# Performance work log

Measured on AMD Instinct MI355X. Metric: run time of the kernel, lower is better.

The kernel has to match this reference:

```python
"""One layer of a bidirectional hybrid encoder trunk.

Layer (sandwich RMSNorm around every sub-layer, macaron half-step FFNs):
  x = x + 1/2 * post1(SwiGLU_1(pre1(x)))
  u = pre_mix(x)
  [c_q | c_kv | k_rope_raw | x_pool | gate_logits] = u @ W_in   (one combined input projection)
  y_attn = MLA(c_q, c_kv, k_rope_raw) @ W_o_attn                 (latent attention, decoupled rotary key)
  y_pool = MultiScalePool(x_pool) @ W_o_pool                      (windows 2/4/8/16, centred, minus token)
  g_attn, g_pool = sigmoid(gate_logits)                           (per-channel gates from the input)
  x = x + post_mix(((g_attn * y_attn) + (g_pool * y_pool)) @ W_out)
  x = x + 1/2 * post2(SwiGLU_2(pre2(x)))
  x = final_norm(x)

Inputs: x (BATCH, SEQ, D_MODEL) float32, positions (BATCH, SEQ) int32, per-layer weights with a
leading DEPTH axis. Output: (BATCH, SEQ, D_MODEL).
"""
import math
import jax, jax.numpy as jnp
from jax import lax

D_MODEL = 1024
BATCH = 8
SEQ = 2048
DEPTH = 1

N_HEADS = 8
QK_NOPE_DIM = 128
QK_ROPE_DIM = 64
V_HEAD_DIM = 128
Q_LORA_RANK = 384
KV_LORA_RANK = 256
ROPE_THETA = 10000.0
Q_BLOCK = 128
POOL_WINDOWS = (2, 4, 8, 16)
POOL_GROUP = 128
POOL_WIDTH = POOL_GROUP * len(POOL_WINDOWS)
D_FF = 2816
MACARON_WEIGHT = 0.5
N_BRANCHES = 2
NORM_EPS = 1e-6
IN_OFFSETS = [
    Q_LORA_RANK,
    Q_LORA_RANK + KV_LORA_RANK,
    Q_LORA_RANK + KV_LORA_RANK + QK_ROPE_DIM,
    Q_LORA_RANK + KV_LORA_RANK + QK_ROPE_DIM + POOL_WIDTH,
]
IN_WIDTH = Q_LORA_RANK + KV_LORA_RANK + QK_ROPE_DIM + POOL_WIDTH + N_BRANCHES * D_MODEL


def _rmsnorm(x, g):
    xf = x.astype(jnp.float32)
    y = xf * lax.rsqrt(jnp.mean(xf * xf, axis=-1, keepdims=True) + NORM_EPS)
    return (y * g.astype(jnp.float32)).astype(x.dtype)


def _swiglu(x, w_gate, w_up, w_down):
    return (jax.nn.silu(x @ w_gate) * (x @ w_up)) @ w_down


def _rope(x, cos, sin):
    half = x.shape[-1] // 2
    x1, x2 = x[..., :half], x[..., half:]
    return jnp.concatenate([x1 * cos - x2 * sin, x2 * cos + x1 * sin], axis=-1)


def _mla(c_q, c_kv, k_r, positions, q_a_norm_g, w_uq, kv_a_norm_g, w_uk, w_uv):
    b, s, _ = c_q.shape
    q = (_rmsnorm(c_q, q_a_norm_g) @ w_uq).reshape(b, s, N_HEADS, QK_NOPE_DIM + QK_ROPE_DIM)
    q_nope, q_rope = q[..., :QK_NOPE_DIM], q[..., QK_NOPE_DIM:]
    c_kv = _rmsnorm(c_kv, kv_a_norm_g)
    k_nope = (c_kv @ w_uk).reshape(b, s, N_HEADS, QK_NOPE_DIM)
    v = (c_kv @ w_uv).reshape(b, s, N_HEADS, V_HEAD_DIM)
    inv_freq = ROPE_THETA ** (-jnp.arange(0, QK_ROPE_DIM, 2, dtype=jnp.float32) / QK_ROPE_DIM)
    ang = positions.astype(jnp.float32)[..., None] * inv_freq
    cos = jnp.cos(ang).astype(c_q.dtype)
    sin = jnp.sin(ang).astype(c_q.dtype)
    k_rope = _rope(k_r, cos, sin)
    q_rope = _rope(q_rope, cos[:, :, None, :], sin[:, :, None, :])
    scale = 1.0 / math.sqrt(QK_NOPE_DIM + QK_ROPE_DIM)
    nb = s // Q_BLOCK

    def to_blocks(t):
        return t.reshape(b, nb, Q_BLOCK, *t.shape[2:]).swapaxes(0, 1)

    def attend(qs):
        qn, qr = qs
        logits = (jnp.einsum('bqhd,bkhd->bhqk', qn, k_nope)
                  + jnp.einsum('bqhd,bkd->bhqk', qr, k_rope))
        p = jax.nn.softmax(logits.astype(jnp.float32) * scale, axis=-1).astype(v.dtype)
        return jnp.einsum('bhqk,bkhd->bqhd', p, v)

    o = lax.map(attend, (to_blocks(q_nope), to_blocks(q_rope)))
    return o.swapaxes(0, 1).reshape(b, s, N_HEADS * V_HEAD_DIM)


def _centred_mean(xg, window):
    s = xg.shape[1]
    xf = xg.astype(jnp.float32)
    csum = jnp.concatenate([jnp.zeros_like(xf[:, :1]), jnp.cumsum(xf, axis=1)], axis=1)
    left = window // 2
    right = window - 1 - left
    t = jnp.arange(s)
    lo = jnp.clip(t - left, 0, s)
    hi = jnp.clip(t + right + 1, 0, s)
    total = jnp.take(csum, hi, axis=1) - jnp.take(csum, lo, axis=1)
    count = (hi - lo).astype(jnp.float32)
    return (total / count[None, :, None]).astype(xg.dtype)


def _pool_mixer(xp, pool_w, pool_scale):
    groups = []
    for gi, w in enumerate(POOL_WINDOWS):
        xg = xp[..., gi * POOL_GROUP:(gi + 1) * POOL_GROUP]
        groups.append(_centred_mean(xg, w) - xg)
    d = jnp.stack(groups, axis=2)
    y = jnp.einsum('bsgc,gcd->bsgd', d, pool_w)
    return y.reshape(xp.shape[0], xp.shape[1], POOL_WIDTH) * pool_scale


def setup_inputs(seed: int = 0) -> dict:
    key = jax.random.key(seed)
    ks = list(jax.random.split(key, 32))

    def dense(k, shape, fan_in):
        return jax.random.normal(k, shape, jnp.float32) * (fan_in ** -0.5)

    def gain(k, shape):
        return 1.0 + 0.05 * jax.random.normal(k, shape, jnp.float32)

    L = DEPTH
    return {
        "x": jax.random.normal(ks[0], (BATCH, SEQ, D_MODEL), jnp.float32),
        "positions": jnp.broadcast_to(jnp.arange(SEQ, dtype=jnp.int32), (BATCH, SEQ)),
        "ffn1_pre_g": gain(ks[1], (L, D_MODEL)),
        "ffn1_w_gate": dense(ks[2], (L, D_MODEL, D_FF), D_MODEL),
        "ffn1_w_up": dense(ks[3], (L, D_MODEL, D_FF), D_MODEL),
        "ffn1_w_down": dense(ks[4], (L, D_FF, D_MODEL), D_FF),
        "ffn1_post_g": gain(ks[5], (L, D_MODEL)),
        "mix_pre_g": gain(ks[6], (L, D_MODEL)),
        "w_in": dense(ks[7], (L, D_MODEL, IN_WIDTH), D_MODEL),
        "q_a_norm_g": gain(ks[8], (L, Q_LORA_RANK)),
        "w_uq": dense(ks[9], (L, Q_LORA_RANK, N_HEADS * (QK_NOPE_DIM + QK_ROPE_DIM)), Q_LORA_RANK),
        "kv_a_norm_g": gain(ks[10], (L, KV_LORA_RANK)),
        "w_uk": dense(ks[11], (L, KV_LORA_RANK, N_HEADS * QK_NOPE_DIM), KV_LORA_RANK),
        "w_uv": dense(ks[12], (L, KV_LORA_RANK, N_HEADS * V_HEAD_DIM), KV_LORA_RANK),
        "w_o_attn": dense(ks[13], (L, N_HEADS * V_HEAD_DIM, D_MODEL), N_HEADS * V_HEAD_DIM),
        "pool_w": dense(ks[14], (L, len(POOL_WINDOWS), POOL_GROUP, POOL_GROUP), POOL_GROUP),
        "pool_scale": gain(ks[15], (L, POOL_WIDTH)),
        "w_o_pool": dense(ks[16], (L, POOL_WIDTH, D_MODEL), POOL_WIDTH),
        "w_out": dense(ks[17], (L, D_MODEL, D_MODEL), D_MODEL),
        "mix_post_g": gain(ks[18], (L, D_MODEL)),
        "ffn2_pre_g": gain(ks[19], (L, D_MODEL)),
        "ffn2_w_gate": dense(ks[20], (L, D_MODEL, D_FF), D_MODEL),
        "ffn2_w_up": dense(ks[21], (L, D_MODEL, D_FF), D_MODEL),
        "ffn2_w_down": dense(ks[22], (L, D_FF, D_MODEL), D_FF),
        "ffn2_post_g": gain(ks[23], (L, D_MODEL)),
        "final_g": gain(ks[24], (L, D_MODEL)),
    }


def reference(x, positions, ffn1_pre_g, ffn1_w_gate, ffn1_w_up, ffn1_w_down, ffn1_post_g,
              mix_pre_g, w_in, q_a_norm_g, w_uq, kv_a_norm_g, w_uk, w_uv, w_o_attn,
              pool_w, pool_scale, w_o_pool, w_out, mix_post_g,
              ffn2_pre_g, ffn2_w_gate, ffn2_w_up, ffn2_w_down, ffn2_post_g, final_g):
    for l in range(DEPTH):
        f1 = _swiglu(_rmsnorm(x, ffn1_pre_g[l]), ffn1_w_gate[l], ffn1_w_up[l], ffn1_w_down[l])
        x = x + MACARON_WEIGHT * _rmsnorm(f1, ffn1_post_g[l])

        u = _rmsnorm(x, mix_pre_g[l])
        z = u @ w_in[l]
        c_q, c_kv, k_r, x_pool, gate_logits = jnp.split(z, IN_OFFSETS, axis=-1)
        y_attn = _mla(c_q, c_kv, k_r, positions, q_a_norm_g[l], w_uq[l],
                      kv_a_norm_g[l], w_uk[l], w_uv[l]) @ w_o_attn[l]
        y_pool = _pool_mixer(x_pool, pool_w[l], pool_scale[l]) @ w_o_pool[l]
        g_attn, g_pool = jnp.split(jax.nn.sigmoid(gate_logits), N_BRANCHES, axis=-1)
        mixed = (g_attn * y_attn + g_pool * y_pool) @ w_out[l]
        x = x + _rmsnorm(mixed, mix_post_g[l])

        f2 = _swiglu(_rmsnorm(x, ffn2_pre_g[l]), ffn2_w_gate[l], ffn2_w_up[l], ffn2_w_down[l])
        x = x + MACARON_WEIGHT * _rmsnorm(f2, ffn2_post_g[l])

        x = _rmsnorm(x, final_g[l])
    return x
```

## Files before the change

### kernel.hip

```cpp
#include <hip/hip_runtime.h>
#include <hip/hip_cooperative_groups.h>
#include <cstdio>
#include <cmath>
#include <cstdint>
namespace cg = cooperative_groups;

#define LAS __attribute__((address_space(3)))
typedef unsigned short bf16_t;
typedef short bf16x8 __attribute__((ext_vector_type(8)));
typedef short s16x4 __attribute__((ext_vector_type(4)));
typedef float f32x2 __attribute__((ext_vector_type(2)));
typedef float f32x4 __attribute__((ext_vector_type(4)));
typedef float f32x16 __attribute__((ext_vector_type(16)));
typedef unsigned u32x4 __attribute__((ext_vector_type(4)));
typedef unsigned u32x2 __attribute__((ext_vector_type(2)));

constexpr int DM = 1024, NB = 8, SEQ = 2048, M = NB * SEQ, NH = 8, QL = 384, KVL = 256, DFF = 2816, INW = 3264;
constexpr float EPS = 1e-6f;
constexpr int NTHREADS = 512, NWAVES = 8;
constexpr int LDS_STAGE = 131072, LDS_BYTES = LDS_STAGE + 16;

constexpr size_t MiB = 1048576;
constexpr size_t OFF_WGU = 0;
constexpr size_t OFF_WD = OFF_WGU + (size_t)5632 * 1024 * 2;
constexpr size_t OFF_WIN = OFF_WD + (size_t)1024 * 2816 * 2;
constexpr size_t OFF_WUQ = OFF_WIN + (size_t)3328 * 1024 * 2;
constexpr size_t OFF_WUKV = OFF_WUQ + (size_t)1536 * 384 * 2;
constexpr size_t OFF_WOA = OFF_WUKV + (size_t)2048 * 256 * 2;
constexpr size_t OFF_WP = OFF_WOA + (size_t)1024 * 1024 * 2;
constexpr size_t OFF_WOUT = OFF_WP + (size_t)1024 * 512 * 2;
constexpr size_t OFF_XN = OFF_WOUT + (size_t)1024 * 1024 * 2;
constexpr size_t OFF_R = OFF_XN + 32 * MiB;
constexpr size_t OFF_F = OFF_R;
constexpr size_t OFF_ZF = OFF_R;
constexpr size_t OFF_KV = OFF_R;
constexpr size_t OFF_H = OFF_R + 64 * MiB;
constexpr size_t OFF_O = OFF_R + 64 * MiB;
constexpr size_t OFF_CQN = OFF_R + 80 * MiB;
constexpr size_t OFF_CKVN = OFF_R + 92 * MiB;
constexpr size_t OFF_TAB = OFF_R + 100 * MiB;
constexpr size_t OFF_Q = OFF_R + 104 * MiB;
constexpr size_t OFF_KR = OFF_R + 152 * MiB;
constexpr size_t OFF_G = OFF_R + 96 * MiB;
constexpr size_t OFF_DP = OFF_R + 176 * MiB;
constexpr size_t WS_END = OFF_R + 192 * MiB;
static_assert(WS_END + 16384 <= 256 * MiB, "workspace");

struct Params {
    const float* x; const int* pos;
    const float *f1_pre, *f1_wg, *f1_wu, *f1_wd, *f1_post;
    const float *mix_pre, *w_in, *qa_g, *w_uq, *kva_g, *w_uk, *w_uv, *w_oa, *pool_w, *pool_scale, *w_op, *w_out, *mix_post;
    const float *f2_pre, *f2_wg, *f2_wu, *f2_wd, *f2_post, *final_g;
    float* out; unsigned char* ws;
    float inv_freq[32];
};

typedef __bf16 bf16x2_t __attribute__((ext_vector_type(2)));
__device__ __forceinline__ unsigned cvt_pk_bf16(float lo, float hi) { const f32x2 v = {lo, hi}; const bf16x2_t r = __builtin_convertvector(v, bf16x2_t); return __builtin_bit_cast(unsigned, r); }
__device__ __forceinline__ float bf_lo(unsigned w) { return __uint_as_float(w << 16); }
__device__ __forceinline__ float bf_hi(unsigned w) { return __uint_as_float(w & 0xffff0000u); }
__device__ __forceinline__ float sigmoidf_fast(float z) { return __builtin_amdgcn_rcpf(1.f + __builtin_amdgcn_exp2f(-1.4426950408889634f * z)); }
__device__ __forceinline__ int fresh_tid() { int t = threadIdx.x; asm volatile("" : "+v"(t)); return t; }
__device__ __forceinline__ float wave_sum(float v) {
#pragma unroll
    for (int o = 1; o < 64; o <<= 1) v += __shfl_xor(v, o);
    return v;
}

namespace pg8 {
// ... 62 lines not shown
        const char* nA = has_next ? (const char*)g.A + (size_t)nxt.pm * tstep : cA; const char* nB = has_next ? (const char*)g.Bt + (size_t)nxt.pn * tstep : cB;
        for (int t = 0; t < nt; t += 2) {
            const bool last = (t == nt - 2);
            const char* a1 = cA + (size_t)(t + 1) * kstep;
            const char* a2 = last ? nA : cA + (size_t)(t + 2) * kstep; const char* b2 = last ? nB : cB + (size_t)(t + 2) * kstep;
            const char* a3 = a2 + kstep; const char* b3 = b2 + kstep;
            PG8_LDB(B0, 0, 0); PG8_SCHED; PG8_LDA(At, 0, 0); PG8_STAGE(PG8_SA(1, 1), a1 + hstep, voffA);
            PG8_WAIT_L(8); PG8_BAR; PG8_WAIT_L(0); PG8_MMA(0, 0, At, B0); PG8_BAR; PG8_SCHED;
            PG8_LDB(B1, 0, 1); PG8_STAGE(PG8_SB(0, 0), b2, voffB);
            PG8_BAR; PG8_WAIT_L(0); PG8_MMA(0, 1, At, B1); PG8_BAR;
            PG8_LDA(At, 0, 1); PG8_STAGE(PG8_SA(0, 0), a2, voffA);
            PG8_BAR; PG8_WAIT_L(0); PG8_MMA(1, 0, At, B0); PG8_BAR; PG8_SCHED;
            PG8_STAGE(PG8_SB(0, 1), b2 + hstep, voffB);
            PG8_WAIT_V(6); PG8_BAR; PG8_MMA(1, 1, At, B1); PG8_BAR;
            PG8_LDB(B0, 1, 0); PG8_SCHED; PG8_LDA(At, 1, 0); PG8_STAGE(PG8_SA(0, 1), a2 + hstep, voffA);
            PG8_WAIT_L(8); PG8_BAR; PG8_WAIT_L(0); PG8_MMA(0, 0, At, B0); PG8_BAR; PG8_SCHED;
            PG8_LDB(B1, 1, 1); PG8_STAGE(PG8_SB(1, 0), b3, voffB);
            PG8_BAR; PG8_WAIT_L(0); PG8_MMA(0, 1, At, B1); PG8_BAR;
            PG8_LDA(At, 1, 1); PG8_STAGE(PG8_SA(1, 0), a3, voffA);
            PG8_BAR; PG8_WAIT_L(0); PG8_MMA(1, 0, At, B0); PG8_BAR; PG8_SCHED;
            PG8_STAGE(PG8_SB(1, 1), b3 + hstep, voffB);
            PG8_WAIT_V(6); PG8_BAR; PG8_MMA(1, 1, At, B1); PG8_BAR;
        }
        { const int t2 = fresh_tid(); E(acc, cur, wr, wc, t2 & 15, (t2 >> 4) & 3); }
        if (!has_next) break;
#pragma unroll
        for (int a = 0; a < 2; ++a)
#pragma unroll
            for (int b = 0; b < 2; ++b)
#pragma unroll
                for (int m = 0; m < 4; ++m)
#pragma unroll
                    for (int n = 0; n < 2; ++n) acc[a][b][m][n] = (f32x4){0.f, 0.f, 0.f, 0.f};
        cur = nxt; cA = nA; cB = nB; ++ui;
    }
    PG8_WAIT_V(0);
    if (wr == 0) PG8_BAR;
    PG8_BAR;
#undef PG8_SA
#undef PG8_SB
#undef PG8_STAGE
#undef PG8_LDA
#undef PG8_LDB
#undef PG8_MMA
#undef PG8_WAIT_V
#undef PG8_WAIT_L
#undef PG8_BAR
#undef PG8_SCHED
}

typedef f32x4 Acc[2][2][4][2];
struct EpiF32 {
    static constexpr bool PERM = false;
    float* C; int ldc;
    __device__ __forceinline__ void operator()(const Acc& acc, const Unit& u, int wr, int wc, int fr, int fq) const {
        const int row0 = u.pm * BM + wr * 64 + fr, col0 = u.pn * BM + wc * 32 + 4 * fq;
#pragma unroll
        for (int ai = 0; ai < 2; ++ai)
#pragma unroll
            for (int m = 0; m < 4; ++m) { float* rowp = C + (size_t)(row0 + ai * HALF + m * 16) * ldc + col0;
#pragma unroll
                for (int bj = 0; bj < 2; ++bj)
#pragma unroll
                    for (int n = 0; n < 2; ++n) *(f32x4*)(rowp + bj * HALF + n * 16) = acc[ai][bj][m][n]; }
    }
};
struct EpiBf16 {
    static constexpr bool PERM = true;
    bf16_t* O; int ldc;
    __device__ __forceinline__ void operator()(const Acc& acc, const Unit& u, int wr, int wc, int fr, int fq) const {
        const int row0 = u.pm * BM + wr * 64 + fr, col0 = u.pn * BM + wc * 32 + 8 * fq;
#pragma unroll
        for (int ai = 0; ai < 2; ++ai)
#pragma unroll
            for (int m = 0; m < 4; ++m) { bf16_t* rowp = O + (size_t)(row0 + ai * HALF + m * 16) * ldc + col0;
#pragma unroll
                for (int bj = 0; bj < 2; ++bj) { const f32x4 v0 = acc[ai][bj][m][0], v1 = acc[ai][bj][m][1];
                    u32x4 w; w.x = cvt_pk_bf16(v0[0], v0[1]); w.y = cvt_pk_bf16(v0[2], v0[3]); w.z = cvt_pk_bf16(v1[0], v1[1]); w.w = cvt_pk_bf16(v1[2], v1[3]);
                    *(u32x4*)(rowp + bj * HALF) = w; } }
    }
};
struct EpiSwiGLU {
    static constexpr bool PERM = true;
    bf16_t* H;
    __device__ __forceinline__ void operator()(const Acc& acc, const Unit& u, int wr, int wc, int fr, int fq) const {
        const int row0 = u.pm * BM + wr * 64 + fr, col0 = u.pn * HALF + wc * 32 + 8 * fq;
#pragma unroll
        for (int ai = 0; ai < 2; ++ai)
#pragma unroll
            for (int m = 0; m < 4; ++m) { bf16_t* rowp = H + (size_t)(row0 + ai * HALF + m * 16) * DFF + col0;
                float h[8];
#pragma unroll
                for (int n = 0; n < 2; ++n)
#pragma unroll
                    for (int j = 0; j < 4; ++j) { const float gt = acc[ai][0][m][n][j], up = acc[ai][1][m][n][j]; h[n * 4 + j] = gt * sigmoidf_fast(gt) * up; }
                u32x4 w; w.x = cvt_pk_bf16(h[0], h[1]); w.y = cvt_pk_bf16(h[2], h[3]); w.z = cvt_pk_bf16(h[4], h[5]); w.w = cvt_pk_bf16(h[6], h[7]);
                *(u32x4*)rowp = w; }
    }
};
struct EpiGate {
    static constexpr bool PERM = true;
    bf16_t* G;
    __device__ __forceinline__ void operator()(const Acc& acc, const Unit& u, int wr, int wc, int fr, int fq) const {
        const int row0 = u.pm * BM + wr * 64 + fr, col0 = u.pn * BM + wc * 32 + 8 * fq;
#pragma unroll
        for (int ai = 0; ai < 2; ++ai)
#pragma unroll
            for (int m = 0; m < 4; ++m) { bf16_t* rowp = G + (size_t)(row0 + ai * HALF + m * 16) * 2048 + col0;
#pragma unroll
                for (int bj = 0; bj < 2; ++bj) { const f32x4 v0 = acc[ai][bj][m][0], v1 = acc[ai][bj][m][1];
                    u32x4 w; w.x = cvt_pk_bf16(sigmoidf_fast(v0[0]), sigmoidf_fast(v0[1])); w.y = cvt_pk_bf16(sigmoidf_fast(v0[2]), sigmoidf_fast(v0[3]));
                    w.z = cvt_pk_bf16(sigmoidf_fast(v1[0]), sigmoidf_fast(v1[1])); w.w = cvt_pk_bf16(sigmoidf_fast(v1[2]), sigmoidf_fast(v1[3]));
                    *(u32x4*)(rowp + bj * HALF) = w; } }
    }
};
struct EpiQ {
    static constexpr bool PERM = true;
    bf16_t* Q; const float* TAB;
    __device__ __forceinline__ void operator()(const Acc& acc, const Unit& u, int wr, int wc, int fr, int fq) const {
        const int row0 = u.pm * BM + wr * 64 + fr, col0 = u.pn * BM + wc * 32 + 8 * fq;
#pragma unroll
        for (int ai = 0; ai < 2; ++ai)
#pragma unroll
            for (int m = 0; m < 4; ++m) { const int row = row0 + ai * HALF + m * 16; bf16_t* rowp = Q + (size_t)row * 1536 + col0;
#pragma unroll
                for (int bj = 0; bj < 2; ++bj) { f32x4 v0 = acc[ai][bj][m][0], v1 = acc[ai][bj][m][1];
                    const int c = col0 + bj * HALF, w = c % 192;
                    if (w >= 128) { const int i0 = (w - 128) >> 1; const f32x4 cs = *(const f32x4*)(TAB + (size_t)row * 64 + i0), sn = *(const f32x4*)(TAB + (size_t)row * 64 + 32 + i0);
                        f32x4 r0, r1;
                        r0[0] = v0[0] * cs[0] - v0[1] * sn[0]; r0[1] = v0[1] * cs[0] + v0[0] * sn[0];
                        r0[2] = v0[2] * cs[1] - v0[3] * sn[1]; r0[3] = v0[3] * cs[1] + v0[2] * sn[1];
                        r1[0] = v1[0] * cs[2] - v1[1] * sn[2]; r1[1] = v1[1] * cs[2] + v1[0] * sn[2];
                        r1[2] = v1[2] * cs[3] - v1[3] * sn[3]; r1[3] = v1[3] * cs[3] + v1[2] * sn[3];
                        v0 = r0; v1 = r1; }
                    u32x4 wv; wv.x = cvt_pk_bf16(v0[0], v0[1]); wv.y = cvt_pk_bf16(v0[2], v0[3]); wv.z = cvt_pk_bf16(v1[0], v1[1]); wv.w = cvt_pk_bf16(v1[2], v1[3]);
                    *(u32x4*)(rowp + bj * HALF) = wv; } }
    }
};
struct EpiT1 {
    static constexpr bool PERM = true;
    const bf16_t* G; bf16_t* F;
    __device__ __forceinline__ void operator()(const Acc& acc, const Unit& u, int wr, int wc, int fr, int fq) const {
        const int row0 = u.pm * BM + wr * 64 + fr, col0 = u.pn * BM + wc * 32 + 8 * fq;
#pragma unroll
        for (int ai = 0; ai < 2; ++ai)
#pragma unroll
            for (int m = 0; m < 4; ++m) { const int row = row0 + ai * HALF + m * 16;
#pragma unroll
                for (int bj = 0; bj < 2; ++bj) { const f32x4 v0 = acc[ai][bj][m][0], v1 = acc[ai][bj][m][1]; const int c = col0 + bj * HALF;
                    const u32x4 gw = *(const u32x4*)(G + (size_t)row * 2048 + c);
                    u32x4 wv;
                    wv.x = cvt_pk_bf16(v0[0] * bf_lo(gw.x), v0[1] * bf_hi(gw.x)); wv.y = cvt_pk_bf16(v0[2] * bf_lo(gw.y), v0[3] * bf_hi(gw.y));
                    wv.z = cvt_pk_bf16(v1[0] * bf_lo(gw.z), v1[1] * bf_hi(gw.z)); wv.w = cvt_pk_bf16(v1[2] * bf_lo(gw.w), v1[3] * bf_hi(gw.w));
                    *(u32x4*)(F + (size_t)row * 1024 + c) = wv; } }
    }
};
struct EpiMX {
    static constexpr bool PERM = true;
    const bf16_t* G; const bf16_t* F; bf16_t* MX;
    __device__ __forceinline__ void operator()(const Acc& acc, const Unit& u, int wr, int wc, int fr, int fq) const {
        const int row0 = u.pm * BM + wr * 64 + fr, col0 = u.pn * BM + wc * 32 + 8 * fq;
#pragma unroll
        for (int ai = 0; ai < 2; ++ai)
#pragma unroll
            for (int m = 0; m < 4; ++m) { const int row = row0 + ai * HALF + m * 16;
#pragma unroll
                for (int bj = 0; bj < 2; ++bj) { const f32x4 v0 = acc[ai][bj][m][0], v1 = acc[ai][bj][m][1]; const int c = col0 + bj * HALF;
                    const u32x4 gw = *(const u32x4*)(G + (size_t)row * 2048 + 1024 + c);
                    const u32x4 tw = *(const u32x4*)(F + (size_t)row * 1024 + c);
                    u32x4 wv;
                    wv.x = cvt_pk_bf16(bf_lo(tw.x) + v0[0] * bf_lo(gw.x), bf_hi(tw.x) + v0[1] * bf_hi(gw.x)); wv.y = cvt_pk_bf16(bf_lo(tw.y) + v0[2] * bf_lo(gw.y), bf_hi(tw.y) + v0[3] * bf_hi(gw.y));
                    wv.z = cvt_pk_bf16(bf_lo(tw.z) + v1[0] * bf_lo(gw.z), bf_hi(tw.z) + v1[1] * bf_hi(gw.z)); wv.w = cvt_pk_bf16(bf_lo(tw.w) + v1[2] * bf_lo(gw.w), bf_hi(tw.w) + v1[3] * bf_hi(gw.w));
                    *(u32x4*)(MX + (size_t)row * 1024 + c) = wv; } }
    }
};
}

namespace att {
constexpr int NW = 8, QBLK = 32, KVBLK = 64;
constexpr float SCALE = 0.07216878364870322f;
constexpr float THR = 8.f;
constexpr int LDQ = 1536, LDKV = 2048, LDKR = 64, LDO = 1024;
constexpr int SHM_V = 64 * 128 * 2, SHM_K = 64 * 128 * 2, SHM_R = 64 * 64 * 2;
constexpr int NQL = 4;
constexpr int OFF_V = 0, OFF_K = 2 * SHM_V, OFF_RP = OFF_K + 2 * SHM_K, OFF_WS = OFF_RP + 2 * SHM_R, OFF_QL = OFF_WS + NW * 64 * 4, SHM_ATTN = OFF_QL + NW * NQL * 1024;
static_assert(SHM_ATTN <= LDS_STAGE, "lds");
#define KSWZ(row, colB) ((row) * 256 + ((colB) ^ (((row) & 7) << 4)))
#define RSWZ(row, colB) ((row) * 128 + ((colB) ^ (((row) & 7) << 4)))
#define SBAR() __builtin_amdgcn_sched_barrier(0)
__device__ __forceinline__ int crow(int r, int hi) { return (r & 3) + 8 * (r >> 2) + 4 * hi; }
__device__ __forceinline__ bf16x8 ld8(const bf16_t* p) { return *reinterpret_cast<const bf16x8*>(p); }

__device__ __forceinline__ void partialSM(f32x16& p0, f32x16& p1, float& m_reg, float& mn, float& alpha) {
    constexpr float C = SCALE * 1.4426950408889634f;
    float pmax = p0[0];
#pragma unroll
// ... 240 lines not shown
                if (MODE == 1) {
#pragma unroll
                    for (int j = 0; j < 4; ++j) *(f32x4*)(xout + row * DM + 4 * (lane + 64 * j)) = xv[r][j];
                }
            }
            float s2 = 0.f;
#pragma unroll
            for (int j = 0; j < 4; ++j) s2 += xv[r][j].x * xv[r][j].x + xv[r][j].y * xv[r][j].y + xv[r][j].z * xv[r][j].z + xv[r][j].w * xv[r][j].w;
            const float r2 = __builtin_amdgcn_rsqf(wave_sum(s2) * (1.f / DM) + EPS);
#pragma unroll
            for (int j = 0; j < 4; ++j) { const f32x4 g = *(const f32x4*)(gnext + 4 * (lane + 64 * j)); const f32x4 y = xv[r][j] * g * r2;
                if (MODE == 2) *(f32x4*)(xout + row * DM + 4 * (lane + 64 * j)) = y;
                else { u32x2 w; w.x = cvt_pk_bf16(y.x, y.y); w.y = cvt_pk_bf16(y.z, y.w); *(u32x2*)(xn + row * DM + 4 * (lane + 64 * j)) = w; } }
        }
    }
}

__global__ void __launch_bounds__(NTHREADS, 2) fwd_megakernel(Params p) {
    extern __shared__ __attribute__((aligned(16))) unsigned char lds[];
    cg::grid_group grid = cg::this_grid();
    volatile LAS unsigned* bst = (volatile LAS unsigned*)((LAS unsigned char*)lds + LDS_STAGE);
    if (threadIdx.x < 2) bst[threadIdx.x] = 0u;
    __syncthreads();
    const XcdBarrier xbar = xcd_barrier_post((unsigned*)(p.ws + WS_END), bst);
#define GRID_SYNC_CG() do { __builtin_amdgcn_fence(__ATOMIC_RELEASE, "agent"); asm volatile("s_waitcnt vmcnt(0)" ::: "memory"); grid.sync(); \
        __builtin_amdgcn_fence(__ATOMIC_ACQUIRE, "agent"); asm volatile("s_waitcnt vmcnt(0)" ::: "memory"); } while (0)
#define GRID_SYNC() xcd_barrier(xbar)
    const int G = gridDim.x, bid = blockIdx.x, NGW = G * NWAVES;
    LAS unsigned char* ldsl = (LAS unsigned char*)lds;
#define PHASE_IDS() const int tid = fresh_tid(), lane = tid & 63, wave = tid >> 6, gw = bid * NWAVES + wave; LAS float* scr = (LAS float*)(ldsl + wave * 8448); (void)scr; (void)gw; (void)lane
    unsigned char* ws = p.ws;
    bf16_t* Wgu = (bf16_t*)(ws + OFF_WGU); bf16_t* Wd = (bf16_t*)(ws + OFF_WD); bf16_t* Win = (bf16_t*)(ws + OFF_WIN); bf16_t* Wuq = (bf16_t*)(ws + OFF_WUQ);
    bf16_t* Wukv = (bf16_t*)(ws + OFF_WUKV); bf16_t* Woa = (bf16_t*)(ws + OFF_WOA); bf16_t* Wp = (bf16_t*)(ws + OFF_WP); bf16_t* Wout = (bf16_t*)(ws + OFF_WOUT);
    bf16_t* XN = (bf16_t*)(ws + OFF_XN); bf16_t* F = (bf16_t*)(ws + OFF_F); float* ZF = (float*)(ws + OFF_ZF); bf16_t* KV = (bf16_t*)(ws + OFF_KV);
    bf16_t* H = (bf16_t*)(ws + OFF_H); bf16_t* O = (bf16_t*)(ws + OFF_O); bf16_t* CQN = (bf16_t*)(ws + OFF_CQN); bf16_t* CKVN = (bf16_t*)(ws + OFF_CKVN);
    float* TAB = (float*)(ws + OFF_TAB); bf16_t* Q = (bf16_t*)(ws + OFF_Q); bf16_t* KR = (bf16_t*)(ws + OFF_KR); bf16_t* Gt = (bf16_t*)(ws + OFF_G); bf16_t* DP = (bf16_t*)(ws + OFF_DP);
    float* X = p.out;

    { PHASE_IDS();
    tr_job<TR_GU>(p.f1_wg, p.f1_wu, 1024, DFF, 5632, Wgu, scr, lane, gw, NGW);
    tr_job<TR_PLAIN>(p.f1_wd, nullptr, DFF, 1024, 1024, Wd, scr, lane, gw, NGW);
    rows_phase<0>(p.x, nullptr, 0.f, nullptr, p.f1_pre, nullptr, XN, gw, NGW, lane); }
    GRID_SYNC_CG();

    pg8::StaticOrder S;
    { pg8::Gemm g{XN, Wgu, M, 5632, 1024}; S.init(M, 5632, G, bid); pg8::EpiSwiGLU E{H}; pg8::gemm_phase(ldsl, g, S, E); }
    {
        const int tail0 = (64 * 22) % G;
        if (tail0 != 0 && bid >= tail0) { PHASE_IDS(); const int tb = bid - tail0, nb = G - tail0, tgw = tb * NWAVES + wave, TNGW = nb * NWAVES;
            tr_job<TR_WIN>(p.w_in, nullptr, 1024, INW, 3328, Win, scr, lane, tgw, TNGW);
            tr_job<TR_UQ>(p.w_uq, nullptr, QL, 1536, 1536, Wuq, scr, lane, tgw, TNGW);
            tr_job<TR_UKV>(p.w_uk, p.w_uv, KVL, 1024, 2048, Wukv, scr, lane, tgw, TNGW);
            tr_job<TR_PLAIN>(p.w_oa, nullptr, 1024, 1024, 1024, Woa, scr, lane, tgw, TNGW);
            tr_job<TR_PLAIN>(p.w_out, nullptr, 1024, 1024, 1024, Wout, scr, lane, tgw, TNGW);
    for (int idx = tb * NTHREADS + tid; idx < 65536; idx += nb * NTHREADS) {
            const int n = idx & 1023, c8 = idx >> 10, g = c8 >> 4, cb = (c8 & 15) * 8;
            float a[8];
    #pragma unroll
            for (int i = 0; i < 8; ++i) a[i] = 0.f;
            for (int j0 = 0; j0 < 128; j0 += 8) { float w[8]; f32x4 pw[8][2];
// ... 15 lines not shown
            tr_job<TR_UKV>(p.w_uk, p.w_uv, KVL, 1024, 2048, Wukv, scr, lane, gw, NGW);
            tr_job<TR_PLAIN>(p.w_oa, nullptr, 1024, 1024, 1024, Woa, scr, lane, gw, NGW);
            tr_job<TR_PLAIN>(p.w_out, nullptr, 1024, 1024, 1024, Wout, scr, lane, gw, NGW);
    for (int idx = tb * NTHREADS + tid; idx < 65536; idx += nb * NTHREADS) {
            const int n = idx & 1023, c8 = idx >> 10, g = c8 >> 4, cb = (c8 & 15) * 8;
            float a[8];
    #pragma unroll
            for (int i = 0; i < 8; ++i) a[i] = 0.f;
            for (int j0 = 0; j0 < 128; j0 += 8) { float w[8]; f32x4 pw[8][2];
    #pragma unroll
                for (int jj = 0; jj < 8; ++jj) w[jj] = p.w_op[(size_t)(g * 128 + j0 + jj) * 1024 + n] * p.pool_scale[g * 128 + j0 + jj];
    #pragma unroll
                for (int i = 0; i < 8; ++i) { pw[i][0] = *(const f32x4*)(p.pool_w + (size_t)(g * 128 + cb + i) * 128 + j0); pw[i][1] = *(const f32x4*)(p.pool_w + (size_t)(g * 128 + cb + i) * 128 + j0 + 4); }
    #pragma unroll
                for (int i = 0; i < 8; ++i)
    #pragma unroll
                    for (int jj = 0; jj < 8; ++jj) a[i] = fmaf(pw[i][jj >> 2][jj & 3], w[jj], a[i]); }
            u32x4 o; o.x = cvt_pk_bf16(a[0], a[1]); o.y = cvt_pk_bf16(a[2], a[3]); o.z = cvt_pk_bf16(a[4], a[5]); o.w = cvt_pk_bf16(a[6], a[7]);
            *(u32x4*)(Wp + (size_t)n * 512 + c8 * 8) = o;
        }
        }
    }
    GRID_SYNC();
    { pg8::Gemm g{H, Wd, M, 1024, DFF}; S.init(M, 1024, G, bid); pg8::EpiBf16 E{F, 1024}; pg8::gemm_phase(ldsl, g, S, E); }
    GRID_SYNC();
    { PHASE_IDS(); rows_phase<1>(p.x, F, 0.5f, p.f1_post, p.mix_pre, X, XN, gw, NGW, lane); }
    GRID_SYNC();
    { pg8::Gemm g{XN, Win, M, 1280, 1024}; S.init(M, 1280, G, bid); pg8::EpiF32 E{ZF, 1280}; pg8::gemm_phase(ldsl, g, S, E); }
    {
        const int tail0 = (64 * 5) % G; PHASE_IDS();
        if (tail0 != 0 && bid >= tail0) { const int tgw = (bid - tail0) * NWAVES + wave, TNGW = (G - tail0) * NWAVES;
            tr_job<TR_GU>(p.f2_wg, p.f2_wu, 1024, DFF, 5632, Wgu, scr, lane, tgw, TNGW);
            tr_job<TR_PLAIN>(p.f2_wd, nullptr, DFF, 1024, 1024, Wd, scr, lane, tgw, TNGW); }
        else if (tail0 == 0) { tr_job<TR_GU>(p.f2_wg, p.f2_wu, 1024, DFF, 5632, Wgu, scr, lane, gw, NGW); tr_job<TR_PLAIN>(p.f2_wd, nullptr, DFF, 1024, 1024, Wd, scr, lane, gw, NGW); }
    }
    GRID_SYNC();
    { PHASE_IDS();
    for (int row = gw; row < M; row += NGW) {
        const float* z = ZF + (size_t)row * 1280;
        {
            f32x4 a = *(const f32x4*)(z + 4 * lane), b = (f32x4){0.f, 0.f, 0.f, 0.f};
            if (lane < 32) b = *(const f32x4*)(z + 4 * (lane + 64));
            float ss = a.x * a.x + a.y * a.y + a.z * a.z + a.w * a.w + b.x * b.x + b.y * b.y + b.z * b.z + b.w * b.w;
            const float r = __builtin_amdgcn_rsqf(wave_sum(ss) * (1.f / QL) + EPS);
            { const f32x4 g = *(const f32x4*)(p.qa_g + 4 * lane); const f32x4 y = a * g * r; u32x2 w; w.x = cvt_pk_bf16(y.x, y.y); w.y = cvt_pk_bf16(y.z, y.w); *(u32x2*)(CQN + (size_t)row * QL + 4 * lane) = w; }
            if (lane < 32) { const f32x4 g = *(const f32x4*)(p.qa_g + 4 * (lane + 64)); const f32x4 y = b * g * r; u32x2 w; w.x = cvt_pk_bf16(y.x, y.y); w.y = cvt_pk_bf16(y.z, y.w); *(u32x2*)(CQN + (size_t)row * QL + 4 * (lane + 64)) = w; }
        }
        {
            const f32x4 a = *(const f32x4*)(z + 384 + 4 * lane);
// ... 22 lines not shown
            *(u32x4*)(DP + (size_t)row * 512 + 8 * lane) = w;
        }
    } }
    GRID_SYNC();
    { pg8::Gemm g{CQN, Wuq, M, 1536, QL}; S.init(M, 1536, G, bid); pg8::EpiQ E{Q, TAB}; pg8::gemm_phase(ldsl, g, S, E); }
    { pg8::Gemm g{CKVN, Wukv, M, 2048, KVL}; S.init(M, 2048, G, bid); pg8::EpiBf16 E{KV, 2048}; pg8::gemm_phase(ldsl, g, S, E); }
    GRID_SYNC();
    {
        const int vcu = (bid & 7) * (G >> 3) + (bid >> 3);
        for (int it = vcu; it < NB * NH * (SEQ / 256); it += G) {
            const int qb = it & 7, h = (it >> 3) & 7, b = it >> 6;
            const size_t tok0 = (size_t)b * SEQ;
            att::attn_body(Q + (tok0 + qb * 256) * 1536 + h * 192, KV + tok0 * 2048 + h * 128, KR + tok0 * 64, KV + tok0 * 2048 + 1024 + h * 128,
                           O + (tok0 + qb * 256) * 1024 + h * 128, SEQ, (char*)lds);
            __syncthreads();
        }
    }
    GRID_SYNC();
    { pg8::Gemm g{XN, Win + (size_t)1280 * 1024, M, 2048, 1024}; S.init(M, 2048, G, bid); pg8::EpiGate E{Gt}; pg8::gemm_phase(ldsl, g, S, E); }
    GRID_SYNC();
    { pg8::Gemm g{O, Woa, M, 1024, 1024}; S.init(M, 1024, G, bid); pg8::EpiT1 E{Gt, F}; pg8::gemm_phase(ldsl, g, S, E); }
    { pg8::Gemm g{DP, Wp, M, 1024, 512}; S.init(M, 1024, G, bid); pg8::EpiMX E{Gt, F, XN}; pg8::gemm_phase(ldsl, g, S, E); }
    GRID_SYNC();
    { pg8::Gemm g{XN, Wout, M, 1024, 1024}; S.init(M, 1024, G, bid); pg8::EpiBf16 E{F, 1024}; pg8::gemm_phase(ldsl, g, S, E); }
    GRID_SYNC();
    { PHASE_IDS();
    rows_phase<1>(X, F, 1.0f, p.mix_post, p.f2_pre, X, XN, gw, NGW, lane); }
    GRID_SYNC();
    { pg8::Gemm g{XN, Wgu, M, 5632, 1024}; S.init(M, 5632, G, bid); pg8::EpiSwiGLU E{H}; pg8::gemm_phase(ldsl, g, S, E); }
    GRID_SYNC();
    { pg8::Gemm g{H, Wd, M, 1024, DFF}; S.init(M, 1024, G, bid); pg8::EpiBf16 E{F, 1024}; pg8::gemm_phase(ldsl, g, S, E); }
    GRID_SYNC();
    { PHASE_IDS(); rows_phase<2>(X, F, 0.5f, p.f2_post, p.final_g, X, nullptr, gw, NGW, lane); }
}

extern "C" void kernel_launch(void* const* d_in, const int* in_sizes, int n_in, void* d_out, int out_size, void* d_ws, size_t ws_size, hipStream_t stream) {
    static int grid_blocks = 0;
    if (grid_blocks == 0) {
        if (n_in != 26 || in_sizes[0] != M * DM || out_size != M * DM || ws_size < WS_END) { fprintf(stderr, "kernel_launch: shape mismatch n_in %d in0 %d out %d ws %zu\n", n_in, n_in > 0 ? in_sizes[0] : -1, out_size, ws_size); grid_blocks = -1; return; }
        int dev = 0, cus = 0, per_cu = 0;
        (void)hipGetDevice(&dev);
        (void)hipDeviceGetAttribute(&cus, hipDeviceAttributeMultiprocessorCount, dev);
        if (hipFuncSetAttribute((const void*)fwd_megakernel, hipFuncAttributeMaxDynamicSharedMemorySize, LDS_BYTES) != hipSuccess) { fprintf(stderr, "kernel_launch: hipFuncSetAttribute failed\n"); grid_blocks = -1; return; }
        if (hipOccupancyMaxActiveBlocksPerMultiprocessor(&per_cu, (const void*)fwd_megakernel, NTHREADS, LDS_BYTES) != hipSuccess || per_cu < 1) { fprintf(stderr, "kernel_launch: occupancy query failed (%d)\n", per_cu); (void)hipGetLastError(); per_cu = 1; }
        grid_blocks = cus * 1;
        if (grid_blocks % 8 != 0) grid_blocks -= grid_blocks % 8;
    }
    if (grid_blocks < 0) return;
    Params p{};
    p.x = (const float*)d_in[0]; p.pos = (const int*)d_in[1];
    p.f1_pre = (const float*)d_in[2]; p.f1_wg = (const float*)d_in[3]; p.f1_wu = (const float*)d_in[4]; p.f1_wd = (const float*)d_in[5]; p.f1_post = (const float*)d_in[6];
    p.mix_pre = (const float*)d_in[7]; p.w_in = (const float*)d_in[8]; p.qa_g = (const float*)d_in[9]; p.w_uq = (const float*)d_in[10]; p.kva_g = (const float*)d_in[11];
    p.w_uk = (const float*)d_in[12]; p.w_uv = (const float*)d_in[13]; p.w_oa = (const float*)d_in[14]; p.pool_w = (const float*)d_in[15]; p.pool_scale = (const float*)d_in[16];
    p.w_op = (const float*)d_in[17]; p.w_out = (const float*)d_in[18]; p.mix_post = (const float*)d_in[19];
    p.f2_pre = (const float*)d_in[20]; p.f2_wg = (const float*)d_in[21]; p.f2_wu = (const float*)d_in[22]; p.f2_wd = (const float*)d_in[23]; p.f2_post = (const float*)d_in[24]; p.final_g = (const float*)d_in[25];
    p.out = (float*)d_out; p.ws = (unsigned char*)d_ws;
    for (int i = 0; i < 32; ++i) p.inv_freq[i] = (float)pow(10000.0, -(2.0 * i) / 64.0);
    if (hipMemsetAsync((char*)d_ws + WS_END, 0, 16384, stream) != hipSuccess) { fprintf(stderr, "kernel_launch: memset failed\n"); return; }
    void* args[] = {&p};
    hipError_t e = hipLaunchCooperativeKernel((const void*)fwd_megakernel, dim3(grid_blocks), dim3(NTHREADS), args, LDS_BYTES, stream);
    if (e != hipSuccess) fprintf(stderr, "cooperative launch failed: %s (grid %d)\n", hipGetErrorString(e), grid_blocks);
}
```

Before: 1.304 ms.

## Fuse residual add and sandwich RMSNorms into down-projection GEMM epilogues

Replaces the separate row-wise residual/norm phases after the FFN down-projections and the W_out GEMM with a GEMM epilogue. The epilogue computes per-row partial sums of squares, publishes them to global slots, and spins on a per-row-panel counter until all 4 column tiles have arrived, then applies post-norm, residual and next pre-norm in registers. This removes three grid-wide barriers and the write/read round trip of the bf16 intermediate F. In exchange it adds intra-phase spin-waits that assume all column tiles of a panel are co-resident (one workgroup per CU on 256 CUs), and the kernel now refuses to launch on other device sizes.

```diff
diff --git a/kernel.hip b/kernel.hip
--- a/kernel.hip
+++ b/kernel.hip
@@ -44,7 +44,8 @@
 constexpr size_t OFF_G = OFF_R + 96 * MiB;
 constexpr size_t OFF_DP = OFF_R + 176 * MiB;
 constexpr size_t WS_END = OFF_R + 192 * MiB;
-static_assert(WS_END + 16384 <= 256 * MiB, "workspace");
+constexpr size_t OFF_BAR = WS_END, OFF_CNT = OFF_BAR + 16384, CTL_BYTES = 16384 + 6 * 16384, OFF_XBUF = OFF_BAR + CTL_BYTES;
+static_assert(OFF_XBUF + 6 * (size_t)M * 16 <= 256 * MiB, "workspace");
 
 struct Params {
     const float* x; const int* pos;
@@ -153,7 +154,7 @@
             PG8_STAGE(PG8_SB(1, 1), b3 + hstep, voffB);
             PG8_WAIT_V(6); PG8_BAR; PG8_MMA(1, 1, At, B1); PG8_BAR;
         }
-        { const int t2 = fresh_tid(); E(acc, cur, wr, wc, t2 & 15, (t2 >> 4) & 3); }
+        if constexpr (!Epi::AFTER_DRAIN) { const int t2 = fresh_tid(); E(acc, cur, wr, wc, t2 & 15, (t2 >> 4) & 3); }
         if (!has_next) break;
 #pragma unroll
         for (int a = 0; a < 2; ++a)
@@ -168,6 +169,7 @@
     PG8_WAIT_V(0);
     if (wr == 0) PG8_BAR;
     PG8_BAR;
+    if constexpr (Epi::AFTER_DRAIN) { const int t2 = fresh_tid(); E.fused(acc, cur, wr, wc, t2 & 15, (t2 >> 4) & 3, lds, t2 >> 6, t2 & 63); }
 #undef PG8_SA
 #undef PG8_SB
 #undef PG8_STAGE
@@ -182,7 +184,7 @@
 
 typedef f32x4 Acc[2][2][4][2];
 struct EpiF32 {
-    static constexpr bool PERM = false;
+    static constexpr bool PERM = false, AFTER_DRAIN = false;
     float* C; int ldc;
     __device__ __forceinline__ void operator()(const Acc& acc, const Unit& u, int wr, int wc, int fr, int fq) const {
         const int row0 = u.pm * BM + wr * 64 + fr, col0 = u.pn * BM + wc * 32 + 4 * fq;
@@ -197,7 +199,7 @@
     }
 };
 struct EpiBf16 {
-    static constexpr bool PERM = true;
+    static constexpr bool PERM = true, AFTER_DRAIN = false;
     bf16_t* O; int ldc;
     __device__ __forceinline__ void operator()(const Acc& acc, const Unit& u, int wr, int wc, int fr, int fq) const {
         const int row0 = u.pm * BM + wr * 64 + fr, col0 = u.pn * BM + wc * 32 + 8 * fq;
@@ -212,7 +214,7 @@
     }
 };
 struct EpiSwiGLU {
-    static constexpr bool PERM = true;
+    static constexpr bool PERM = true, AFTER_DRAIN = false;
     bf16_t* H;
     __device__ __forceinline__ void operator()(const Acc& acc, const Unit& u, int wr, int wc, int fr, int fq) const {
         const int row0 = u.pm * BM + wr * 64 + fr, col0 = u.pn * HALF + wc * 32 + 8 * fq;
@@ -230,7 +232,7 @@
     }
 };
 struct EpiGate {
-    static constexpr bool PERM = true;
+    static constexpr bool PERM = true, AFTER_DRAIN = false;
     bf16_t* G;
     __device__ __forceinline__ void operator()(const Acc& acc, const Unit& u, int wr, int wc, int fr, int fq) const {
         const int row0 = u.pm * BM + wr * 64 + fr, col0 = u.pn * BM + wc * 32 + 8 * fq;
@@ -246,7 +248,7 @@
     }
 };
 struct EpiQ {
-    static constexpr bool PERM = true;
+    static constexpr bool PERM = true, AFTER_DRAIN = false;
     bf16_t* Q; const float* TAB;
     __device__ __forceinline__ void operator()(const Acc& acc, const Unit& u, int wr, int wc, int fr, int fq) const {
         const int row0 = u.pm * BM + wr * 64 + fr, col0 = u.pn * BM + wc * 32 + 8 * fq;
@@ -269,7 +271,7 @@
     }
 };
 struct EpiT1 {
-    static constexpr bool PERM = true;
+    static constexpr bool PERM = true, AFTER_DRAIN = false;
     const bf16_t* G; bf16_t* F;
     __device__ __forceinline__ void operator()(const Acc& acc, const Unit& u, int wr, int wc, int fr, int fq) const {
         const int row0 = u.pm * BM + wr * 64 + fr, col0 = u.pn * BM + wc * 32 + 8 * fq;
@@ -287,7 +289,7 @@
     }
 };
 struct EpiMX {
-    static constexpr bool PERM = true;
+    static constexpr bool PERM = true, AFTER_DRAIN = false;
     const bf16_t* G; const bf16_t* F; bf16_t* MX;
     __device__ __forceinline__ void operator()(const Acc& acc, const Unit& u, int wr, int wc, int fr, int fq) const {
         const int row0 = u.pm * BM + wr * 64 + fr, col0 = u.pn * BM + wc * 32 + 8 * fq;
@@ -303,6 +305,72 @@
                     wv.x = cvt_pk_bf16(bf_lo(tw.x) + v0[0] * bf_lo(gw.x), bf_hi(tw.x) + v0[1] * bf_hi(gw.x)); wv.y = cvt_pk_bf16(bf_lo(tw.y) + v0[2] * bf_lo(gw.y), bf_hi(tw.y) + v0[3] * bf_hi(gw.y));
                     wv.z = cvt_pk_bf16(bf_lo(tw.z) + v1[0] * bf_lo(gw.z), bf_hi(tw.z) + v1[1] * bf_hi(gw.z)); wv.w = cvt_pk_bf16(bf_lo(tw.w) + v1[2] * bf_lo(gw.w), bf_hi(tw.w) + v1[3] * bf_hi(gw.w));
                     *(u32x4*)(MX + (size_t)row * 1024 + c) = wv; } }
+    }
+};
+
+struct PanelSumSq {
+    float* xbuf;
+    unsigned* cnt;
+    __device__ __forceinline__ void run(const Acc& v, const Unit& u, int wr, int wc, int fr, int fq, LAS unsigned char* lds, int wid, int lane) const {
+        LAS float* P = (LAS float*)lds; LAS float* S = (LAS float*)(lds + 4096);
+#pragma unroll
+        for (int ai = 0; ai < 2; ++ai)
+#pragma unroll
+            for (int m = 0; m < 4; ++m) { float q = 0.f;
+#pragma unroll
+                for (int bj = 0; bj < 2; ++bj)
+#pragma unroll
+                    for (int n = 0; n < 2; ++n) { const f32x4 x = v[ai][bj][m][n]; q += (x[0] * x[0] + x[1] * x[1]) + (x[2] * x[2] + x[3] * x[3]); }
+                q += __shfl_xor(q, 16); q += __shfl_xor(q, 32);
+                if (fq == 0) P[(ai * HALF + wr * 64 + m * 16 + fr) * 4 + wc] = q; }
+        asm volatile("s_waitcnt lgkmcnt(0)" ::: "memory"); __builtin_amdgcn_s_barrier(); asm volatile("" ::: "memory");
+        const int row = wid * 32 + (lane & 31);
+        if (lane < 32) { const float t = (P[row * 4 + 0] + P[row * 4 + 1]) + (P[row * 4 + 2] + P[row * 4 + 3]);
+            __hip_atomic_store(xbuf + ((size_t)(u.pm * BM + row) * 4 + u.pn), t, __ATOMIC_RELAXED, __HIP_MEMORY_SCOPE_AGENT); }
+        asm volatile("s_waitcnt vmcnt(0)" ::: "memory");
+        if (lane == 0) __hip_atomic_fetch_add(cnt + 64 * u.pm, 1u, __ATOMIC_RELAXED, __HIP_MEMORY_SCOPE_AGENT);
+        if (wid == 0) { unsigned sp = 0u;
+            while ((unsigned)__builtin_amdgcn_readfirstlane(__hip_atomic_load(cnt + 64 * u.pm, __ATOMIC_RELAXED, __HIP_MEMORY_SCOPE_AGENT)) < 32u) { __builtin_amdgcn_s_sleep(1); if (++sp > (1u << 22)) break; }
+            __builtin_amdgcn_fence(__ATOMIC_ACQUIRE, "agent"); }
+        asm volatile("s_waitcnt vmcnt(0) lgkmcnt(0)" ::: "memory"); __builtin_amdgcn_s_barrier(); asm volatile("" ::: "memory");
+        if (lane < 32) { const float* slot = xbuf + (size_t)(u.pm * BM + row) * 4; float tot = 0.f;
+#pragma unroll
+            for (int t = 0; t < 4; ++t) tot += __hip_atomic_load(slot + t, __ATOMIC_RELAXED, __HIP_MEMORY_SCOPE_AGENT);
+            S[row] = __builtin_amdgcn_rsqf(tot * (1.f / 1024.f) + EPS); }
+        asm volatile("s_waitcnt lgkmcnt(0)" ::: "memory"); __builtin_amdgcn_s_barrier(); asm volatile("" ::: "memory");
+    }
+};
+template <bool FINAL> struct EpiResNorm {
+    static constexpr bool PERM = false, AFTER_DRAIN = true;
+    const float* base; float* out; bf16_t* xn; float wt; const float* gpost; const float* gnext; PanelSumSq st1, st2;
+    __device__ __forceinline__ void operator()(const Acc&, const Unit&, int, int, int, int) const {}
+    __device__ __forceinline__ void fused(Acc& acc, const Unit& u, int wr, int wc, int fr, int fq, LAS unsigned char* lds, int wid, int lane) const {
+        const LAS float* S = (const LAS float*)(lds + 4096);
+        const int col0 = u.pn * BM + wc * 32 + 4 * fq;
+        st1.run(acc, u, wr, wc, fr, fq, lds, wid, lane);
+#pragma unroll
+        for (int ai = 0; ai < 2; ++ai)
+#pragma unroll
+            for (int m = 0; m < 4; ++m) { const int r = ai * HALF + wr * 64 + m * 16 + fr; const float sr = S[r] * wt; const size_t off = (size_t)(u.pm * BM + r) * 1024 + col0;
+#pragma unroll
+                for (int bj = 0; bj < 2; ++bj)
+#pragma unroll
+                    for (int n = 0; n < 2; ++n) { const f32x4 bs = *(const f32x4*)(base + off + bj * HALF + n * 16); const f32x4 g = *(const f32x4*)(gpost + col0 + bj * HALF + n * 16);
+                        acc[ai][bj][m][n] = bs + acc[ai][bj][m][n] * g * sr; }
+                asm volatile("" : "+v"(acc[ai][0][m][0]), "+v"(acc[ai][0][m][1]), "+v"(acc[ai][1][m][0]), "+v"(acc[ai][1][m][1]));
+                if (m & 1) asm volatile("" ::: "memory"); }
+        st2.run(acc, u, wr, wc, fr, fq, lds, wid, lane);
+#pragma unroll
+        for (int ai = 0; ai < 2; ++ai)
+#pragma unroll
+            for (int m = 0; m < 4; ++m) { const int r = ai * HALF + wr * 64 + m * 16 + fr; const float sr = S[r]; const size_t off = (size_t)(u.pm * BM + r) * 1024 + col0;
+#pragma unroll
+                for (int bj = 0; bj < 2; ++bj)
+#pragma unroll
+                    for (int n = 0; n < 2; ++n) { const f32x4 x1 = acc[ai][bj][m][n]; const f32x4 g = *(const f32x4*)(gnext + col0 + bj * HALF + n * 16); const f32x4 o = x1 * g * sr;
+                        if (FINAL) *(f32x4*)(out + off + bj * HALF + n * 16) = o;
+                        else { *(f32x4*)(out + off + bj * HALF + n * 16) = x1; u32x2 w; w.x = cvt_pk_bf16(o[0], o[1]); w.y = cvt_pk_bf16(o[2], o[3]); *(u32x2*)(xn + off + bj * HALF + n * 16) = w; } }
+                asm volatile("" ::: "memory"); }
     }
 };
 }
@@ -589,7 +657,7 @@
     volatile LAS unsigned* bst = (volatile LAS unsigned*)((LAS unsigned char*)lds + LDS_STAGE);
     if (threadIdx.x < 2) bst[threadIdx.x] = 0u;
     __syncthreads();
-    const XcdBarrier xbar = xcd_barrier_post((unsigned*)(p.ws + WS_END), bst);
+    const XcdBarrier xbar = xcd_barrier_post((unsigned*)(p.ws + OFF_BAR), bst);
 #define GRID_SYNC_CG() do { __builtin_amdgcn_fence(__ATOMIC_RELEASE, "agent"); asm volatile("s_waitcnt vmcnt(0)" ::: "memory"); grid.sync(); \
         __builtin_amdgcn_fence(__ATOMIC_ACQUIRE, "agent"); asm volatile("s_waitcnt vmcnt(0)" ::: "memory"); } while (0)
 #define GRID_SYNC() xcd_barrier(xbar)
@@ -603,6 +671,7 @@
     bf16_t* H = (bf16_t*)(ws + OFF_H); bf16_t* O = (bf16_t*)(ws + OFF_O); bf16_t* CQN = (bf16_t*)(ws + OFF_CQN); bf16_t* CKVN = (bf16_t*)(ws + OFF_CKVN);
     float* TAB = (float*)(ws + OFF_TAB); bf16_t* Q = (bf16_t*)(ws + OFF_Q); bf16_t* KR = (bf16_t*)(ws + OFF_KR); bf16_t* Gt = (bf16_t*)(ws + OFF_G); bf16_t* DP = (bf16_t*)(ws + OFF_DP);
     float* X = p.out;
+    float* xbuf0 = (float*)(ws + OFF_XBUF); unsigned* cnt0 = (unsigned*)(ws + OFF_CNT);
 
     { PHASE_IDS();
     tr_job<TR_GU>(p.f1_wg, p.f1_wu, 1024, DFF, 5632, Wgu, scr, lane, gw, NGW);
@@ -664,9 +733,8 @@
         }
     }
     GRID_SYNC();
-    { pg8::Gemm g{H, Wd, M, 1024, DFF}; S.init(M, 1024, G, bid); pg8::EpiBf16 E{F, 1024}; pg8::gemm_phase(ldsl, g, S, E); }
-    GRID_SYNC();
-    { PHASE_IDS(); rows_phase<1>(p.x, F, 0.5f, p.f1_post, p.mix_pre, X, XN, gw, NGW, lane); }
+    { pg8::Gemm g{H, Wd, M, 1024, DFF}; S.init(M, 1024, G, bid);
+      pg8::EpiResNorm<false> E{p.x, X, XN, 0.5f, p.f1_post, p.mix_pre, pg8::PanelSumSq{xbuf0, cnt0}, pg8::PanelSumSq{xbuf0 + (size_t)M * 4, cnt0 + 4096}}; pg8::gemm_phase(ldsl, g, S, E); }
     GRID_SYNC();
     { pg8::Gemm g{XN, Win, M, 1280, 1024}; S.init(M, 1280, G, bid); pg8::EpiF32 E{ZF, 1280}; pg8::gemm_phase(ldsl, g, S, E); }
     {
@@ -735,16 +803,13 @@
     { pg8::Gemm g{O, Woa, M, 1024, 1024}; S.init(M, 1024, G, bid); pg8::EpiT1 E{Gt, F}; pg8::gemm_phase(ldsl, g, S, E); }
     { pg8::Gemm g{DP, Wp, M, 1024, 512}; S.init(M, 1024, G, bid); pg8::EpiMX E{Gt, F, XN}; pg8::gemm_phase(ldsl, g, S, E); }
     GRID_SYNC();
-    { pg8::Gemm g{XN, Wout, M, 1024, 1024}; S.init(M, 1024, G, bid); pg8::EpiBf16 E{F, 1024}; pg8::gemm_phase(ldsl, g, S, E); }
-    GRID_SYNC();
-    { PHASE_IDS();
-    rows_phase<1>(X, F, 1.0f, p.mix_post, p.f2_pre, X, XN, gw, NGW, lane); }
+    { pg8::Gemm g{XN, Wout, M, 1024, 1024}; S.init(M, 1024, G, bid);
+      pg8::EpiResNorm<false> E{X, X, XN, 1.0f, p.mix_post, p.f2_pre, pg8::PanelSumSq{xbuf0 + (size_t)M * 8, cnt0 + 2 * 4096}, pg8::PanelSumSq{xbuf0 + (size_t)M * 12, cnt0 + 3 * 4096}}; pg8::gemm_phase(ldsl, g, S, E); }
     GRID_SYNC();
     { pg8::Gemm g{XN, Wgu, M, 5632, 1024}; S.init(M, 5632, G, bid); pg8::EpiSwiGLU E{H}; pg8::gemm_phase(ldsl, g, S, E); }
     GRID_SYNC();
-    { pg8::Gemm g{H, Wd, M, 1024, DFF}; S.init(M, 1024, G, bid); pg8::EpiBf16 E{F, 1024}; pg8::gemm_phase(ldsl, g, S, E); }
-    GRID_SYNC();
-    { PHASE_IDS(); rows_phase<2>(X, F, 0.5f, p.f2_post, p.final_g, X, nullptr, gw, NGW, lane); }
+    { pg8::Gemm g{H, Wd, M, 1024, DFF}; S.init(M, 1024, G, bid);
+      pg8::EpiResNorm<true> E{X, X, nullptr, 0.5f, p.f2_post, p.final_g, pg8::PanelSumSq{xbuf0 + (size_t)M * 16, cnt0 + 4 * 4096}, pg8::PanelSumSq{xbuf0 + (size_t)M * 20, cnt0 + 5 * 4096}}; pg8::gemm_phase(ldsl, g, S, E); }
 }
 
 extern "C" void kernel_launch(void* const* d_in, const int* in_sizes, int n_in, void* d_out, int out_size, void* d_ws, size_t ws_size, hipStream_t stream) {
@@ -757,7 +822,7 @@
         if (hipFuncSetAttribute((const void*)fwd_megakernel, hipFuncAttributeMaxDynamicSharedMemorySize, LDS_BYTES) != hipSuccess) { fprintf(stderr, "kernel_launch: hipFuncSetAttribute failed\n"); grid_blocks = -1; return; }
         if (hipOccupancyMaxActiveBlocksPerMultiprocessor(&per_cu, (const void*)fwd_megakernel, NTHREADS, LDS_BYTES) != hipSuccess || per_cu < 1) { fprintf(stderr, "kernel_launch: occupancy query failed (%d)\n", per_cu); (void)hipGetLastError(); per_cu = 1; }
         grid_blocks = cus * 1;
-        if (grid_blocks % 8 != 0) grid_blocks -= grid_blocks % 8;
+        if (grid_blocks != 256) { fprintf(stderr, "kernel_launch: built for 256 CUs (one workgroup each), device has %d\n", cus); grid_blocks = -1; return; }
     }
     if (grid_blocks < 0) return;
     Params p{};
@@ -769,7 +834,7 @@
     p.f2_pre = (const float*)d_in[20]; p.f2_wg = (const float*)d_in[21]; p.f2_wu = (const float*)d_in[22]; p.f2_wd = (const float*)d_in[23]; p.f2_post = (const float*)d_in[24]; p.final_g = (const float*)d_in[25];
     p.out = (float*)d_out; p.ws = (unsigned char*)d_ws;
     for (int i = 0; i < 32; ++i) p.inv_freq[i] = (float)pow(10000.0, -(2.0 * i) / 64.0);
-    if (hipMemsetAsync((char*)d_ws + WS_END, 0, 16384, stream) != hipSuccess) { fprintf(stderr, "kernel_launch: memset failed\n"); return; }
+    if (hipMemsetAsync((char*)d_ws + OFF_BAR, 0, CTL_BYTES, stream) != hipSuccess) { fprintf(stderr, "kernel_launch: memset failed\n"); return; }
     void* args[] = {&p};
     hipError_t e = hipLaunchCooperativeKernel((const void*)fwd_megakernel, dim3(grid_blocks), dim3(NTHREADS), args, LDS_BYTES, stream);
     if (e != hipSuccess) fprintf(stderr, "cooperative launch failed: %s (grid %d)\n", hipGetErrorString(e), grid_blocks);
```

New measurement: 1.289 ms. About the same (-1.2%).
